# Performance work log

Measured on AMD Instinct MI355X. Metric: run time of the kernel, lower is better.

## Reference

```python
import jax, jax.numpy as jnp
from jax import lax
import numpy as np

D_MODEL = 1024
BATCH = 2
SEQ = 8192
DEPTH = 2
DEC_BATCH = 128
DEC_SEQ = 1
PAST_LEN = 16384

HEAD_DIM = 64
H_A = 8
KV_A = 2
G_A = H_A // KV_A
D_A = H_A * HEAD_DIM
WINDOW = 128
ROT_DIM = HEAD_DIM // 4
ROPE_THETA = 500000.0
G_B = 4
D_B = G_B * HEAD_DIM
CHUNK_B = 128
H_C = 4
DK_C = 64
DV_C = 64
D_C = H_C * DV_C
CHUNK_C = 32
D_MIX = D_A + D_B + D_C
IN_SIZES = (D_A, KV_A * HEAD_DIM, KV_A * HEAD_DIM, D_B, D_B, H_C * DK_C, H_C * DK_C, D_C, D_C)
D_IN = 2304
D_FF = 2816
ALPHA = (2 * DEPTH) ** 0.25
BETA = (8 * DEPTH) ** -0.25
LN_EPS = 1e-5
RMS_EPS = 1e-6
NEG_BIG = -1e30
N_MOD = 9


def layer_norm(x, g, b):
    xf = x.astype(jnp.float32)
    mu = jnp.mean(xf, axis=-1, keepdims=True)
    var = jnp.mean(jnp.square(xf - mu), axis=-1, keepdims=True)
    return ((xf - mu) * lax.rsqrt(var + LN_EPS) * g.astype(jnp.float32) + b.astype(jnp.float32)).astype(x.dtype)


def rms_norm(x, g):
    xf = x.astype(jnp.float32)
    return xf * lax.rsqrt(jnp.mean(jnp.square(xf), axis=-1, keepdims=True) + RMS_EPS) * g.astype(jnp.float32)


def modulate(x, shift, scale):
    return x * (1 + scale) + shift


def post_norm(x, y, gate, g, b):
    return layer_norm(ALPHA * x + (1 + gate) * y, g, b)


def swiglu(h, w_in, w_out):
    a, g = jnp.split(h @ w_in, 2, axis=-1)
    return (jax.nn.silu(g) * a) @ w_out


def rope(x, pos):
    half = ROT_DIM // 2
    inv = ROPE_THETA ** (-jnp.arange(half, dtype=jnp.float32) * 2.0 / ROT_DIM)
    ang = pos.astype(jnp.float32)[:, None] * inv[None, :]
    cos = jnp.cos(ang)[None, :, None, :]
    sin = jnp.sin(ang)[None, :, None, :]
    xr = x[..., :ROT_DIM].astype(jnp.float32)
    x1, x2 = xr[..., :half], xr[..., half:]
    rot = jnp.concatenate([x1 * cos - x2 * sin, x2 * cos + x1 * sin], axis=-1)
    return jnp.concatenate([rot.astype(x.dtype), x[..., ROT_DIM:]], axis=-1)


def sink_probs(s, sink):
    sk = jnp.broadcast_to(sink.astype(jnp.float32).reshape(KV_A, G_A, 1, 1), s.shape[:-1] + (1,))
    return jax.nn.softmax(jnp.concatenate([s, sk], axis=-1), axis=-1)[..., :-1]


def swa_prompt(q, k, v, sink):
    B, T = q.shape[:2]
    nb = T // WINDOW
    qb = q.reshape(B, nb, WINDOW, KV_A, G_A, HEAD_DIM)

    def with_prev(t):
        t = t.reshape(B, nb, WINDOW, KV_A, HEAD_DIM)
        prev = jnp.pad(t, ((0, 0), (1, 0), (0, 0), (0, 0), (0, 0)))[:, :-1]
        return jnp.concatenate([prev, t], axis=2)

    kk, vv = with_prev(k), with_prev(v)
    s = jnp.einsum('bnqkgd,bnskd->bnkgqs', qb, kk, preferred_element_type=jnp.float32) * (HEAD_DIM ** -0.5)
    qi = jnp.arange(WINDOW)[:, None] + WINDOW
    kj = jnp.arange(2 * WINDOW)[None, :]
    band = (kj <= qi) & (qi - kj < WINDOW)
    mask = band[None] & ((jnp.arange(nb)[:, None, None] > 0) | (kj >= WINDOW)[None])
    s = jnp.where(mask[None, :, None, None], s, NEG_BIG)
    p = sink_probs(s, sink)
    o = jnp.einsum('bnkgqs,bnskd->bnqkgd', p.astype(vv.dtype), vv)
    return o.reshape(B, T, D_A)


def swa_sample(q, k, v, sink, k_cache, v_cache):
    B, T = q.shape[:2]
    W = k_cache.shape[1]
    kk = jnp.concatenate([k_cache.astype(k.dtype), k], axis=1)
    vv = jnp.concatenate([v_cache.astype(v.dtype), v], axis=1)
    qpos = PAST_LEN + jnp.arange(T)
    kpos = PAST_LEN - W + jnp.arange(W + T)
    mask = (kpos[None, :] <= qpos[:, None]) & (qpos[:, None] - kpos[None, :] < WINDOW)
    qh = q.reshape(B, T, KV_A, G_A, HEAD_DIM)
    s = jnp.einsum('btkgd,bskd->bkgts', qh, kk, preferred_element_type=jnp.float32) * (HEAD_DIM ** -0.5)
    s = jnp.where(mask, s, NEG_BIG)
    p = sink_probs(s, sink)
    o = jnp.einsum('bkgts,bskd->btkgd', p.astype(vv.dtype), vv)
    return o.reshape(B, T, D_A)


def spatial_gate(u, v, ws, bs):
    B, T = u.shape[:2]
    Tp = -(-T // CHUNK_B) * CHUNK_B
    vp = jnp.pad(v, ((0, 0), (0, Tp - T), (0, 0))).reshape(B, Tp // CHUNK_B, CHUNK_B, G_B, HEAD_DIM)
    causal = jnp.tril(jnp.ones((CHUNK_B, CHUNK_B), dtype=bool))
    wm = jnp.where(causal[None], ws, 0)
    mixed = jnp.einsum('gts,bnsgc->bntgc', wm, vp) + bs.T[None, None, :, :, None]
    mixed = mixed.reshape(B, Tp, D_B)[:, :T]
    return u * mixed


def hgrn2(q, lf, k, i, S0):
    B, T = q.shape[:2]
    L = min(CHUNK_C, T)
    Tp = -(-T // L) * L

    def chunks(t):
        t = jnp.pad(t, ((0, 0), (0, Tp - T), (0, 0), (0, 0)))
        return t.reshape(B, Tp // L, L, H_C, t.shape[-1]).transpose(1, 0, 3, 2, 4)

    causal = jnp.tril(jnp.ones((L, L), dtype=bool))[:, :, None]

    def step(S, xs):
        qc, lfc, kc, ic = xs
        b = jnp.cumsum(lfc, axis=2)
        inter = jnp.einsum('bhtk,bhkv->bhtv', qc * jnp.exp(b), S)
        diff = b[:, :, :, None, :] - b[:, :, None, :, :]
        decay = jnp.where(causal, jnp.exp(jnp.where(causal, diff, 0.0)), 0.0)
        att = jnp.einsum('bhtk,bhsk,bhtsk->bhts', qc, kc, decay)
        o = inter + jnp.einsum('bhts,bhsv->bhtv', att, ic)
        bl = b[:, :, -1]
        S = jnp.exp(bl)[..., None] * S + jnp.einsum('bhsk,bhsv->bhkv', kc * jnp.exp(bl[:, :, None] - b), ic)
        return S, o

    S, o = lax.scan(step, S0, (chunks(q), chunks(lf), chunks(k), chunks(i)))
    o = o.transpose(1, 0, 3, 2, 4).reshape(B, Tp, H_C, DV_C)[:, :T]
    return o, S


def trunk(x, c, positions, k_cache, v_cache, s_cache, w_in, w_out, attn_sinks, gmlp_ln_g, gmlp_ln_b,
          gmlp_ws, gmlp_bs, hgrn_lb, hgrn_norm_g, ffn1_in, ffn1_out, ffn2_in, ffn2_out, ada_w, ada_b,
          ln_g, ln_b):
    sample = k_cache is not None
    B, T = x.shape[:2]
    idx = [int(n) for n in np.cumsum(IN_SIZES)[:-1]]
    P = jax.nn.softmax(hgrn_lb.astype(jnp.float32), axis=0)
    lb_all = jnp.cumsum(P, axis=0) - P[0]
    ks_, vs_, gs_, ss_ = [], [], [], []
    for l in range(DEPTH):
        m = jnp.split((jax.nn.silu(c) @ ada_w[l] + ada_b[l])[:, None, :], N_MOD, axis=-1)
        x = post_norm(x, 0.5 * swiglu(modulate(x, m[0], m[1]), ffn1_in[l], ffn1_out[l]), m[2], ln_g[l, 0], ln_b[l, 0])
        h = modulate(x, m[3], m[4])
        q, k, v, u, gv, cq, cf, ci, cg = jnp.split(h @ w_in[l], idx, axis=-1)
        q = rope(q.reshape(B, T, H_A, HEAD_DIM), positions)
        k = rope(k.reshape(B, T, KV_A, HEAD_DIM), positions)
        v = v.reshape(B, T, KV_A, HEAD_DIM)
        if sample:
            o_a = swa_sample(q, k, v, attn_sinks[l], k_cache[l], v_cache[l])
            ks_.append(k)
            vs_.append(v)
            S0 = s_cache[l].astype(jnp.float32)
        else:
            o_a = swa_prompt(q, k, v, attn_sinks[l])
            wb = min(WINDOW, T)
            ks_.append(k[:, T - wb:])
            vs_.append(v[:, T - wb:])
            S0 = jnp.zeros((B, H_C, DK_C, DV_C), jnp.float32)
        vn = layer_norm(gv, gmlp_ln_g[l], gmlp_ln_b[l])
        o_b = spatial_gate(u, vn, gmlp_ws[l], gmlp_bs[l])
        if sample:
            gs_.append(vn)
        lb = lb_all[l]
        f = lb + (1.0 - lb) * jax.nn.sigmoid(cf.astype(jnp.float32))
        log_f = jnp.log(f).reshape(B, T, H_C, DK_C)
        key_c = (1.0 - f).reshape(B, T, H_C, DK_C)
        o_c, S = hgrn2(cq.reshape(B, T, H_C, DK_C).astype(jnp.float32), log_f, key_c,
                       ci.reshape(B, T, H_C, DV_C).astype(jnp.float32), S0)
        ss_.append(S)
        o_c = rms_norm(o_c, hgrn_norm_g[l]) * jax.nn.silu(cg.reshape(B, T, H_C, DV_C).astype(jnp.float32))
        o_c = o_c.reshape(B, T, D_C).astype(x.dtype)
        mix = jnp.concatenate([o_a, o_b, o_c], axis=-1) @ w_out[l]
        x = post_norm(x, mix, m[5], ln_g[l, 1], ln_b[l, 1])
        x = post_norm(x, 0.5 * swiglu(modulate(x, m[6], m[7]), ffn2_in[l], ffn2_out[l]), m[8], ln_g[l, 2], ln_b[l, 2])
    g_state = jnp.stack(gs_, axis=0) if sample else None
    return x, jnp.stack(ks_, axis=0), jnp.stack(vs_, axis=0), g_state, jnp.stack(ss_, axis=0)


def setup_inputs(seed: int = 0) -> dict:
    key = jax.random.key(seed)
    ks = jax.random.split(key, 26)
    f32 = jnp.float32

    def nrm(k, shape, scale):
        return jax.random.normal(k, shape, f32) * scale

    W_BUF = min(WINDOW, PAST_LEN)
    return {
        'x_prompt': nrm(ks[0], (BATCH, SEQ, D_MODEL), 1.0),
        'x_sample': nrm(ks[1], (DEC_BATCH, DEC_SEQ, D_MODEL), 1.0),
        'cache_k': nrm(ks[2], (DEPTH, DEC_BATCH, W_BUF, KV_A, HEAD_DIM), 1.0),
        'cache_v': nrm(ks[3], (DEPTH, DEC_BATCH, W_BUF, KV_A, HEAD_DIM), 1.0),
        'state_hgrn': nrm(ks[4], (DEPTH, DEC_BATCH, H_C, DK_C, DV_C), 0.5),
        'c_prompt': nrm(ks[5], (BATCH, D_MODEL), 1.0),
        'c_sample': nrm(ks[6], (DEC_BATCH, D_MODEL), 1.0),
        'w_in': nrm(ks[7], (DEPTH, D_MODEL, D_IN), D_MODEL ** -0.5),
        'w_out': nrm(ks[8], (DEPTH, D_MIX, D_MODEL), BETA * D_MIX ** -0.5),
        'attn_sinks': nrm(ks[9], (DEPTH, H_A), 0.5),
        'gmlp_ln_g': 1.0 + nrm(ks[10], (DEPTH, D_B), 0.02),
        'gmlp_ln_b': nrm(ks[11], (DEPTH, D_B), 0.02),
        'gmlp_ws': nrm(ks[12], (DEPTH, G_B, CHUNK_B, CHUNK_B), CHUNK_B ** -0.5),
        'gmlp_bs': 1.0 + nrm(ks[13], (DEPTH, G_B, CHUNK_B), 0.02),
        'hgrn_lb': nrm(ks[14], (DEPTH, H_C * DK_C), 1.0),
        'hgrn_norm_g': 1.0 + nrm(ks[15], (DEPTH, DV_C), 0.02),
        'ffn1_in': nrm(ks[16], (DEPTH, D_MODEL, 2 * D_FF), D_MODEL ** -0.5),
        'ffn1_out': nrm(ks[17], (DEPTH, D_FF, D_MODEL), BETA * D_FF ** -0.5),
        'ffn2_in': nrm(ks[18], (DEPTH, D_MODEL, 2 * D_FF), D_MODEL ** -0.5),
        'ffn2_out': nrm(ks[19], (DEPTH, D_FF, D_MODEL), BETA * D_FF ** -0.5),
        'ada_w': nrm(ks[20], (DEPTH, D_MODEL, N_MOD * D_MODEL), 0.2 * D_MODEL ** -0.5),
        'ada_b': nrm(ks[21], (DEPTH, N_MOD * D_MODEL), 0.02),
        'ln_g': 1.0 + nrm(ks[22], (DEPTH, 3, D_MODEL), 0.02),
        'ln_b': nrm(ks[23], (DEPTH, 3, D_MODEL), 0.02),
    }


def reference(x_prompt, x_sample, cache_k, cache_v, state_hgrn, c_prompt, c_sample, w_in, w_out,
              attn_sinks, gmlp_ln_g, gmlp_ln_b, gmlp_ws, gmlp_bs, hgrn_lb, hgrn_norm_g, ffn1_in,
              ffn1_out, ffn2_in, ffn2_out, ada_w, ada_b, ln_g, ln_b):
    pos_p = jnp.arange(x_prompt.shape[1])
    pos_s = PAST_LEN + jnp.arange(x_sample.shape[1])
    y_prompt, k_win_prompt, v_win_prompt, _, hgrn_state_prompt = trunk(
        x_prompt, c_prompt, pos_p, None, None, None, w_in, w_out, attn_sinks, gmlp_ln_g, gmlp_ln_b,
# ... rest of the reference not shown
```

## Files before the change

### kernel.hip

```cpp
#include <hip/hip_runtime.h>
#include <hip/hip_cooperative_groups.h>
#include <cstdio>
#include <cstdint>
namespace cg = cooperative_groups;

constexpr int DM = 1024, SEQ = 8192, MP = 16384, DECB = 128, MR = MP + DECB, MPAD = 16640;
constexpr int DIN = 2304, DFF = 2816, MODW = 9216, NCROW = 130, DEPTH = 2;
constexpr float ALPHA_F = 1.41421356237f;
__device__ __forceinline__ int crow_of(int r) { return r < MP ? (r >> 13) : (r < MR ? 2 + (r - MP) : 129); }

namespace pg8 {
#define PG8_LAS __attribute__((address_space(3)))
typedef unsigned short bf16_t;
typedef short bf16x8 __attribute__((ext_vector_type(8)));
typedef float f32x4 __attribute__((ext_vector_type(4)));
typedef unsigned u32x4 __attribute__((ext_vector_type(4)));
constexpr int BM = 256, BK = 64, HALF = 128, HTB = HALF * BK * 2  , STAGE_BYTES = 8 * HTB, NXCD = 8, WGM = 8;

__host__ __device__ __forceinline__ int lds_byte(int r, int c) { const int st = (r >> 4) * 2 + (c >> 5), rr = r & 15, cc = c & 31, ob = rr * 64 + cc * 2; return st * 1024 + (ob ^ (((ob >> 9) & 1) << 5)); }
__host__ __device__ __forceinline__ void stage_rc(int b, int& R, int& C) { const int st = b / 1024, sb = b % 1024, swz = sb ^ (((sb >> 9) & 1) << 5); R = (st >> 1) * 16 + swz / 64; C = (st & 1) * 32 + (swz % 64) / 2; }
__host__ __device__ __forceinline__ int perm32(int rho) { const int n = rho >> 4, i = rho & 15; return 8 * (i >> 2) + 4 * n + (i & 3); }

struct Unit { int pm, pn; };
struct Gemm { const bf16_t* A; const bf16_t* Bt; int M, N, K; };
// ... 218 lines not shown
        if constexpr (ALIGN_EPI) { if (wr == 0) PG8_BAR; }
        if (!E.after_drain()) { E(acc, cur, wr, wc, fr, fq); S.done(cur); }
        if (!has_next) break;
#pragma unroll
        for (int a = 0; a < 2; ++a)
#pragma unroll
            for (int b = 0; b < 2; ++b)
#pragma unroll
                for (int m = 0; m < 4; ++m)
#pragma unroll
                    for (int n = 0; n < 2; ++n) acc[a][b][m][n] = (f32x4){0.f, 0.f, 0.f, 0.f};
        cur = nxt; cA = nA; cB = nB; ++ui;
        if constexpr (ALIGN_EPI) { if (wr == 1) PG8_BAR; }
    }
    PG8_WAIT_V(0);
    if constexpr (!ALIGN_EPI) { if (wr == 0) PG8_BAR; }
    PG8_BAR;
    if (E.after_drain()) { E.fused(acc, cur, wr, wc, fr, fq, lds, wid, lane); S.done(cur); }
#undef PG8_SA
#undef PG8_SB
#undef PG8_STAGE
#undef PG8_LDA
#undef PG8_LDB
#undef PG8_MMA
#undef PG8_WAIT_V
#undef PG8_WAIT_L
#undef PG8_BAR
#undef PG8_SCHED
}
}

constexpr size_t MiB = 1u << 20;
constexpr size_t WS_FFIN = 1 * MiB;
constexpr size_t WS_FFOUT = 45 * MiB;
constexpr size_t WS_WIN = 67 * MiB;
constexpr size_t WS_WOUT = 76 * MiB;
constexpr size_t WS_MOD = 80 * MiB;
constexpr size_t WS_ROPE = 90 * MiB;
constexpr size_t WS_H = 91 * MiB;
constexpr size_t WS_ACT = 124 * MiB;
constexpr size_t WS_PROJ = 124 * MiB;
constexpr size_t WS_MIX = 198 * MiB;
constexpr size_t WS_HGS = 297 * MiB;
constexpr size_t WS_HGD = 235 * MiB;
constexpr size_t WS_YS = 236 * MiB;
constexpr size_t WS_ST = 238 * MiB;
constexpr size_t WS_XB = 240 * MiB;
constexpr size_t WS_OL = 273 * MiB;
constexpr size_t WS_QT = 289 * MiB;
constexpr size_t WS_END = 305 * MiB;
constexpr size_t O_Y = 0, O_KWIN = 16908288, O_VWIN = 16973824, O_HSP = 17039360, O_KNEW = 17104896, O_VNEW = 17137664, O_GV = 17170432, O_HSS = 17235968;

constexpr int LDS_BYTES = 147456;
constexpr int NPH = 26;

#define LAS __attribute__((address_space(3)))
typedef unsigned short bf16_t;
typedef short bf16x8 __attribute__((ext_vector_type(8)));
typedef float f32x4 __attribute__((ext_vector_type(4)));
typedef unsigned u32x4 __attribute__((ext_vector_type(4)));
typedef unsigned u32x2 __attribute__((ext_vector_type(2)));

__device__ __forceinline__ float bf2f(unsigned h) { return __uint_as_float(h << 16); }
__device__ __forceinline__ unsigned f2bf(float f) { unsigned u = __float_as_uint(f); return (u + 0x7fffu + ((u >> 16) & 1u)) >> 16; }
__device__ __forceinline__ unsigned pk2(float lo, float hi) { return f2bf(lo) | (f2bf(hi) << 16); }
__device__ __forceinline__ void unpack8(const u32x4 w, float* x) {
    x[0] = __uint_as_float(w.x << 16); x[1] = __uint_as_float(w.x & 0xffff0000u); x[2] = __uint_as_float(w.y << 16); x[3] = __uint_as_float(w.y & 0xffff0000u);
    x[4] = __uint_as_float(w.z << 16); x[5] = __uint_as_float(w.z & 0xffff0000u); x[6] = __uint_as_float(w.w << 16); x[7] = __uint_as_float(w.w & 0xffff0000u);
}
__device__ __forceinline__ u32x4 pack8(const float* x) { u32x4 w; w.x = pk2(x[0], x[1]); w.y = pk2(x[2], x[3]); w.z = pk2(x[4], x[5]); w.w = pk2(x[6], x[7]); return w; }
__device__ __forceinline__ float sigmoid_f(float x) { return 1.0f / (1.0f + __expf(-x)); }
__device__ __forceinline__ float silu2(float x) { return x * __builtin_amdgcn_rcpf(1.0f + __expf(-x)); }
__device__ __forceinline__ float wave_sum(float v) {
#pragma unroll
    for (int o = 1; o < 64; o <<= 1) v += __shfl_xor(v, o);
    return v;
}
__device__ __forceinline__ float wave_max(float v) {
#pragma unroll
    for (int o = 1; o < 64; o <<= 1) v = fmaxf(v, __shfl_xor(v, o));
    return v;
}

struct Args { const float* in[24]; float* out; unsigned char* ws; int ph_lo, ph_hi; };

struct Ctx {
    LAS unsigned char* lds;
    int tid, lane, wave, G, bid;
    const float* const* in;
    float* out; unsigned char* ws;
};
#define IN(i) (C.in[i])
#define WSP(T, off) ((T*)(C.ws + (off)))

__device__ __forceinline__ void transpose_item(const float* W, int K, int N, bf16_t* WT, int k0, int n0, int drow, LAS float* scr, int lane) {
    f32x4 v[16];
    const float* src = W + (size_t)(k0 + (lane >> 4)) * N + n0 + (lane & 15) * 4;
#pragma unroll
    for (int i = 0; i < 16; ++i) v[i] = *(const f32x4*)(src + (size_t)(4 * i) * N);
#pragma unroll
    for (int i = 0; i < 16; ++i) { LAS float* d = scr + (4 * i + (lane >> 4)) * 65 + (lane & 15) * 4; d[0] = v[i].x; d[1] = v[i].y; d[2] = v[i].z; d[3] = v[i].w; }
    asm volatile("s_waitcnt lgkmcnt(0)" ::: "memory");
    const int c = lane & 7;
#pragma unroll
    for (int j = 0; j < 8; ++j) { const int n = (lane >> 3) + 8 * j; const LAS float* s = scr + (8 * c) * 65 + n;
        u32x4 o; o.x = pk2(s[0 * 65], s[1 * 65]); o.y = pk2(s[2 * 65], s[3 * 65]); o.z = pk2(s[4 * 65], s[5 * 65]); o.w = pk2(s[6 * 65], s[7 * 65]);
        *(u32x4*)(WT + (size_t)(drow + n) * K + k0 + 8 * c) = o; }
    asm volatile("s_waitcnt lgkmcnt(0)" ::: "memory");
}
constexpr int N_TR_LAYER = 2 * 16 * 88 + 2 * 44 * 16 + 16 * 36 + 16 * 16;
__device__ __forceinline__ void transpose_dispatch(const Ctx& C, int l, int it) {
    LAS float* scr = (LAS float*)(C.lds + C.wave * 16640);
    constexpr int I_FI = 16 * 88, I_FO = 44 * 16, I_WI = 16 * 36, I_WO = 16 * 16;
    int r = it;
    if (r < 2 * I_FI) { const int f = r / I_FI, q = r % I_FI, mi = l * 2 + f; const int kb = q / 88, nb = q % 88, n0 = nb * 64;
        const int half = n0 >= DFF ? 1 : 0, j0 = n0 - half * DFF, drow = 256 * (j0 >> 7) + 128 * half + (j0 & 127);
        transpose_item(IN(f ? 18 : 16) + (size_t)l * DM * 2 * DFF, DM, 2 * DFF, WSP(bf16_t, WS_FFIN) + (size_t)mi * 2 * DFF * DM, kb * 64, n0, drow, scr, C.lane); return; }
    r -= 2 * I_FI;
    if (r < 2 * I_FO) { const int f = r / I_FO, q = r % I_FO, mi = l * 2 + f; const int kb = q / 16, nb = q % 16;
        transpose_item(IN(f ? 19 : 17) + (size_t)l * DFF * DM, DFF, DM, WSP(bf16_t, WS_FFOUT) + (size_t)mi * DM * DFF, kb * 64, nb * 64, nb * 64, scr, C.lane); return; }
    r -= 2 * I_FO;
    if (r < I_WI) { const int q = r; const int kb = q / 36, nb = q % 36;
        transpose_item(IN(7) + (size_t)l * DM * DIN, DM, DIN, WSP(bf16_t, WS_WIN) + (size_t)l * DIN * DM, kb * 64, nb * 64, nb * 64, scr, C.lane); return; }
    r -= I_WI;
    if (r < I_WO) { const int q = r; const int kb = q / 16, nb = q % 16;
        transpose_item(IN(8) + (size_t)l * DM * DM, DM, DM, WSP(bf16_t, WS_WOUT) + (size_t)l * DM * DM, kb * 64, nb * 64, nb * 64, scr, C.lane); }
}
__device__ __forceinline__ void ada_item(const Ctx& C, int item) {
    LAS bf16_t* As = (LAS bf16_t*)C.lds;
    const int l = item / 72, n0 = (item % 72) * 128 + C.wave * 16, lane = C.lane, fr = lane & 15, fq = lane >> 4;
    const float* W = IN(20) + (size_t)l * DM * MODW + n0 + fr;
    f32x4 acc[9];
#pragma unroll
    for (int i = 0; i < 9; ++i) acc[i] = (f32x4){0.f, 0.f, 0.f, 0.f};
#pragma unroll 1
    for (int kc = 0; kc < 4; ++kc) {
        __syncthreads();
        for (int e = C.tid; e < 144 * 32; e += 512) { const int r = e >> 5, k8 = (e & 31) * 8; u32x4 w = (u32x4){0u, 0u, 0u, 0u};
            if (r < NCROW) { const float* cp = (r < 2 ? IN(5) + (size_t)r * DM : IN(6) + (size_t)(r - 2) * DM) + kc * 256 + k8;
                const f32x4 a = *(const f32x4*)cp, b = *(const f32x4*)(cp + 4);
                w.x = pk2(silu2(a.x), silu2(a.y)); w.y = pk2(silu2(a.z), silu2(a.w)); w.z = pk2(silu2(b.x), silu2(b.y)); w.w = pk2(silu2(b.z), silu2(b.w)); }
            *(LAS u32x4*)(As + r * 264 + k8) = w; }
        __syncthreads();
        const float* Wk = W + (size_t)(kc * 256 + fq * 8) * MODW;
#pragma unroll 4
        for (int ks = 0; ks < 8; ++ks) {
            float bv[8];
#pragma unroll
            for (int j = 0; j < 8; ++j) bv[j] = Wk[(size_t)(ks * 32 + j) * MODW];
            const bf16x8 bf = __builtin_bit_cast(bf16x8, pack8(bv));
#pragma unroll
            for (int mt = 0; mt < 9; ++mt) { const bf16x8 av = *(const LAS bf16x8*)(As + (mt * 16 + fr) * 264 + ks * 32 + fq * 8);
                acc[mt] = __builtin_amdgcn_mfma_f32_16x16x32_bf16(av, bf, acc[mt], 0, 0, 0); }
        }
    }
    const float bias = IN(21)[l * MODW + n0 + fr];
    float* mo = WSP(float, WS_MOD) + (size_t)l * NCROW * MODW + n0 + fr;
#pragma unroll
    for (int mt = 0; mt < 9; ++mt)
#pragma unroll
        for (int i = 0; i < 4; ++i) { const int r = mt * 16 + fq * 4 + i; if (r < NCROW) mo[(size_t)r * MODW] = acc[mt][i] + bias; }
}
__device__ __forceinline__ void phase_prologue(const Ctx& C, int rep = 0) {
    {
        float* rt = WSP(float, WS_ROPE);
        for (int e = C.bid * 512 + C.tid; e < 8193 * 8; e += C.G * 512) {
            const int p = e >> 3, i = e & 7; const int pos = (p == 8192) ? 16384 : p;
            const float invf = exp2f(-(float)i * 2.3664460711655217f);
            const double rev = (double)pos * (double)invf * 0.15915494309189535;
            const float r = (float)((rev - rint(rev)) * 6.283185307179586);
            rt[p * 16 + i] = __cosf(r); rt[p * 16 + 8 + i] = __sinf(r);
        }
    }
    unsigned* ctr = WSP(unsigned, 0) + rep * 64;
    volatile LAS int* sitem = (volatile LAS int*)(C.lds + LDS_BYTES - 16);
    for (;;) {
        __syncthreads();
        if (C.tid == 0) *sitem = (int)atomicAdd(ctr, 1u);
        __syncthreads();
        const int it = *sitem;
        if (it >= 144 + 2 * (N_TR_LAYER / 8)) break;
        if (it < 144) ada_item(C, it); else { const int q = it - 144; transpose_dispatch(C, q / (N_TR_LAYER / 8), (q % (N_TR_LAYER / 8)) * 8 + C.wave); }
    }
}

__device__ __forceinline__ void phase_mod0(const Ctx& C) {
    const int gw = C.bid * 8 + C.wave, NGW = C.G * 8;
    const float* mod = WSP(float, WS_MOD);
#define ROWSRC(r) ((r) < MP ? IN(0) + (size_t)(r) * DM : IN(1) + (size_t)((r) - MP) * DM)
    f32x4 nx[4];
    if (gw < MR) { const float* xs = ROWSRC(gw);
#pragma unroll
        for (int j = 0; j < 4; ++j) nx[j] = *(const f32x4*)(xs + 4 * C.lane + 256 * j); }
    for (int r = gw; r < MR; r += NGW) {
        f32x4 x[4];
#pragma unroll
        for (int j = 0; j < 4; ++j) x[j] = nx[j];
        const int rn = r + NGW;
        if (rn < MR) { const float* xs = ROWSRC(rn);
#pragma unroll
            for (int j = 0; j < 4; ++j) nx[j] = *(const f32x4*)(xs + 4 * C.lane + 256 * j); }
        const float* mp = mod + (size_t)crow_of(r) * MODW;
        bf16_t* ho = WSP(bf16_t, WS_H) + (size_t)r * DM;
#pragma unroll
        for (int j = 0; j < 4; ++j) { const int c = 4 * C.lane + 256 * j;
            const f32x4 sh = *(const f32x4*)(mp + c), sc = *(const f32x4*)(mp + DM + c);
            const f32x4 h = x[j] * (sc + 1.0f) + sh;
            u32x2 w; w.x = pk2(h.x, h.y); w.y = pk2(h.z, h.w); *(u32x2*)(ho + c) = w; }
    }
#undef ROWSRC
}

__device__ __forceinline__ void ln_finish(const Ctx& C, int r, float (&v)[2][8], const f32x4 (&gv)[2][2], const f32x4 (&bv)[2][2], const float* mp, bool last, float* ST) {
    float s = 0.f;
#pragma unroll
    for (int j = 0; j < 2; ++j)
#pragma unroll
        for (int e = 0; e < 8; ++e) s += v[j][e];
    const float mean = wave_sum(s) * (1.0f / DM); float s2 = 0.f;
#pragma unroll
    for (int j = 0; j < 2; ++j)
#pragma unroll
        for (int e = 0; e < 8; ++e) { v[j][e] -= mean; s2 += v[j][e] * v[j][e]; }
    const float rstd = 1.0f / sqrtf(wave_sum(s2) * (1.0f / DM) + 1e-5f);
    if (!last && C.lane == 0) { ST[2 * r] = mean; ST[2 * r + 1] = rstd; }
#pragma unroll
    for (int j = 0; j < 2; ++j) { const int c = 8 * C.lane + 512 * j;
        float y[8];
#pragma unroll
        for (int e = 0; e < 8; ++e) y[e] = v[j][e] * rstd * gv[j][e >> 2][e & 3] + bv[j][e >> 2][e & 3];
        if (last) { float* yo = C.out + (size_t)r * DM + c; *(f32x4*)yo = (f32x4){y[0], y[1], y[2], y[3]}; *(f32x4*)(yo + 4) = (f32x4){y[4], y[5], y[6], y[7]}; }
        else { const f32x4 sh0 = *(const f32x4*)(mp + c), sh1 = *(const f32x4*)(mp + c + 4), sc0 = *(const f32x4*)(mp + DM + c), sc1 = *(const f32x4*)(mp + DM + c + 4);
            float h[8];
#pragma unroll
            for (int e = 0; e < 8; ++e) h[e] = y[e] * ((e < 4 ? sc0[e & 3] : sc1[e & 3]) + 1.0f) + (e < 4 ? sh0[e & 3] : sh1[e & 3]);
            *(u32x4*)(WSP(bf16_t, WS_H) + (size_t)r * DM + c) = pack8(h); }
    }
}
__device__ __forceinline__ void phase_ln(const Ctx& C, int l, int which, int rep = 0) {
    const int gw = C.bid * 8 + C.wave, NGW = C.G * 8;
    const int li = l * 3 + which;
    const float* g = IN(22) + (size_t)li * DM; const float* bb = IN(23) + (size_t)li * DM;
    const bool has_prev = (li > 0), last = (li == 3 * DEPTH - 1);
    const float* pg = IN(22) + (size_t)(has_prev ? li - 1 : 0) * DM; const float* pb = IN(23) + (size_t)(has_prev ? li - 1 : 0) * DM;
    int ml = l, si = (which == 0) ? 3 : 6;
    if (which == 2) { ml = l + 1; si = 0; }
    const float* mod = WSP(float, WS_MOD) + (size_t)(last ? 0 : ml) * NCROW * MODW + (size_t)si * DM;
    const float* gatep = WSP(float, WS_MOD) + (size_t)l * NCROW * MODW + (size_t)(which == 0 ? 2 : which == 1 ? 5 : 8) * DM;
    const float rscale = (which == 1) ? 1.0f : 0.5f;
    float* ST = WSP(float, WS_ST);
    bf16_t* XB = WSP(bf16_t, WS_XB);
    f32x4 gv[2][2], bv[2][2];
#pragma unroll
    for (int j = 0; j < 2; ++j)
#pragma unroll
        for (int q = 0; q < 2; ++q) { gv[j][q] = *(const f32x4*)(g + 8 * C.lane + 512 * j + 4 * q); bv[j][q] = *(const f32x4*)(bb + 8 * C.lane + 512 * j + 4 * q); }
    {
        u32x4 nv[2];
        if (gw < MP) { nv[0] = *(const u32x4*)(XB + (size_t)gw * DM + 8 * C.lane); nv[1] = *(const u32x4*)(XB + (size_t)gw * DM + 8 * C.lane + 512); }
        for (int r = gw; r < MP; r += NGW) {
            float v[2][8]; unpack8(nv[0], v[0]); unpack8(nv[1], v[1]);
            const int rn = r + NGW;
            if (rn < MP) { nv[0] = *(const u32x4*)(XB + (size_t)rn * DM + 8 * C.lane); nv[1] = *(const u32x4*)(XB + (size_t)rn * DM + 8 * C.lane + 512); }
            ln_finish(C, r, v, gv, bv, mod + (size_t)(r >> 13) * MODW, last, ST);
        }
    }
// ... 55 lines not shown
                    for (int e = 0; e < 8; ++e) { const float cs = rc[j][e >> 2][e & 3], sn = rc[j][2 + (e >> 2)][e & 3]; kf[e] = (seg == 0) ? (kf[e] * cs - of[e] * sn) : (kf[e] * cs + of[e] * sn); }
                    kw = pack8(kf); }
                *(LAS u32x4*)(Ks + key * 72 + seg * 8) = kw;
                unpack8(vwv[j], vf);
                const int pk = vperm(key);
#pragma unroll
                for (int e = 0; e < 8; ++e) Vt[(seg * 8 + e) * 264 + pk] = (bf16_t)(__float_as_uint(vf[e]) >> 16);
                if (blk == 63 && key >= 128) {
                    unpack8(kw, kf);
                    const size_t o = ((size_t)((l * 2 + b) * 128 + (key - 128)) * 2 + kvh) * 64 + seg * 8;
                    *(f32x4*)(C.out + O_KWIN + o) = (f32x4){kf[0], kf[1], kf[2], kf[3]}; *(f32x4*)(C.out + O_KWIN + o + 4) = (f32x4){kf[4], kf[5], kf[6], kf[7]};
                    *(f32x4*)(C.out + O_VWIN + o) = (f32x4){vf[0], vf[1], vf[2], vf[3]}; *(f32x4*)(C.out + O_VWIN + o + 4) = (f32x4){vf[4], vf[5], vf[6], vf[7]};
                }
            }
        }
    }
    __syncthreads();
    const int w = C.wave, lane = C.lane, fr = lane & 15, fq = lane >> 4;
    const int hq = kvh * 4 + (w >> 1);
    const float sink = IN(9)[l * 8 + hq];
    bf16_t* MIX = WSP(bf16_t, WS_MIX) + (size_t)b * SEQ * DM;
#pragma unroll
    for (int st = 0; st < 4; ++st) {
        const int isub = (w & 1) * 4 + st; const int t = blk * 128 + isub * 16 + fr;
        u32x4 q0w = qpre0[st]; const u32x4 q1w = qpre1[st];
        {
            float x[8], o[8]; unpack8(q0w, x);
#pragma unroll
            for (int e = 0; e < 8; ++e) o[e] = __shfl_xor(x[e], 16);
            if (fq < 2) {
#pragma unroll
                for (int e = 0; e < 8; ++e) { const float cs = rcs[st][e >> 2][e & 3], sn = rcs[st][2 + (e >> 2)][e & 3]; x[e] = (fq == 0) ? (x[e] * cs - o[e] * sn) : (x[e] * cs + o[e] * sn); }
                q0w = pack8(x);
            }
        }
        const bf16x8 q0 = __builtin_bit_cast(bf16x8, q0w), q1 = __builtin_bit_cast(bf16x8, q1w);
        const int kbase = 32 * (isub >> 1);
        f32x4 s[10];
#pragma unroll
        for (int j = 0; j < 10; ++j) {
            const LAS bf16_t* kp = Ks + (kbase + 16 * j + fr) * 72 + fq * 8;
            const bf16x8 a0 = *(const LAS bf16x8*)kp, a1 = *(const LAS bf16x8*)(kp + 32);
            f32x4 z = (f32x4){0.f, 0.f, 0.f, 0.f};
            z = __builtin_amdgcn_mfma_f32_16x16x32_bf16(a0, q0, z, 0, 0, 0);
            s[j] = __builtin_amdgcn_mfma_f32_16x16x32_bf16(a1, q1, z, 0, 0, 0);
        }
        const int qi = 128 + isub * 16 + fr;
        float mx = sink;
#pragma unroll
        for (int j = 0; j < 10; ++j)
#pragma unroll
            for (int i = 0; i < 4; ++i) { const int kj = kbase + 16 * j + 4 * fq + i;
                const bool valid = (kj <= qi) && (qi - kj < 128) && (blk > 0 || kj >= 128);
                const float v = valid ? s[j][i] * 0.125f : -1e30f; s[j][i] = v; mx = fmaxf(mx, v); }
        mx = fmaxf(mx, __shfl_xor(mx, 16)); mx = fmaxf(mx, __shfl_xor(mx, 32));
        float sum = 0.f;
#pragma unroll
        for (int j = 0; j < 10; ++j)
#pragma unroll
            for (int i = 0; i < 4; ++i) { const float p = __expf(s[j][i] - mx); s[j][i] = p; sum += p; }
        sum += __shfl_xor(sum, 16); sum += __shfl_xor(sum, 32); sum += __expf(sink - mx);
        const float rl = 1.0f / sum;
        f32x4 o[4];
#pragma unroll
        for (int dt = 0; dt < 4; ++dt) o[dt] = (f32x4){0.f, 0.f, 0.f, 0.f};
#pragma unroll
        for (int g = 0; g < 5; ++g) {
            u32x4 pw; pw.x = pk2(s[2 * g][0], s[2 * g][1]); pw.y = pk2(s[2 * g][2], s[2 * g][3]); pw.z = pk2(s[2 * g + 1][0], s[2 * g + 1][1]); pw.w = pk2(s[2 * g + 1][2], s[2 * g + 1][3]);
            const bf16x8 pb = __builtin_bit_cast(bf16x8, pw);
#pragma unroll
            for (int dt = 0; dt < 4; ++dt) {
                const bf16x8 av = *(const LAS bf16x8*)(Vt + (dt * 16 + fr) * 264 + kbase + 32 * g + fq * 8);
                o[dt] = __builtin_amdgcn_mfma_f32_16x16x32_bf16(av, pb, o[dt], 0, 0, 0);
            }
        }
        bf16_t* op = MIX + (size_t)t * DM + hq * 64 + 4 * fq;
#pragma unroll
        for (int dt = 0; dt < 4; ++dt) { u32x2 wv; wv.x = pk2(o[dt][0] * rl, o[dt][1] * rl); wv.y = pk2(o[dt][2] * rl, o[dt][3] * rl); *(u32x2*)(op + dt * 16) = wv; }
    }
}

__device__ __forceinline__ float hgrn_lb(const Ctx& C, int l, int j) { return l == 0 ? 0.f : sigmoid_f(IN(14)[256 + j] - IN(14)[j]); }
typedef float f32x2 __attribute__((ext_vector_type(2)));
#define LDS_BARRIER() asm volatile("s_waitcnt lgkmcnt(0)\n\ts_barrier" ::: "memory")
__device__ __forceinline__ void hgrn_local_item(const Ctx& C, int l, int pair, int xmode = 0) {
    const int hi = C.tid >> 8, tl = C.tid & 255, wl = (C.tid >> 6) & 3;
    const int chain = pair >> 5, chunk = (pair & 31) * 2 + hi, b = chain >> 2, h = chain & 3, t0 = chunk * 128;
    LAS float* base = (LAS float*)C.lds + hi * 12288;
    LAS float* Fs = base; LAS float* Qt = base + 1024; LAS float* Is = base + 2048; LAS float* Qs = base + 3072; LAS float* Ob = base + 4096;
    const int lane = C.lane, kg = lane >> 3, vp = lane & 7, v0 = 16 * wl + 2 * vp;
    float* HS = WSP(float, WS_HGS) + (size_t)(chain * 64 + chunk) * 4096;
    f32x2 Sa[4], Sb2[4], D2[4];
#pragma unroll
    for (int j = 0; j < 4; ++j) { Sa[j] = (f32x2){0.f, 0.f}; Sb2[j] = (f32x2){0.f, 0.f}; D2[j] = (f32x2){1.f, 1.f}; }
    const int tt = tl >> 4, c4 = (tl & 15) * 4;
    f32x4 lbv;
    lbv.x = hgrn_lb(C, l, h * 64 + c4); lbv.y = hgrn_lb(C, l, h * 64 + c4 + 1); lbv.z = hgrn_lb(C, l, h * 64 + c4 + 2); lbv.w = hgrn_lb(C, l, h * 64 + c4 + 3);
    const bf16_t* P = WSP(bf16_t, WS_PROJ) + (size_t)(b * SEQ + t0) * DIN + h * 64 + c4;
    const bool qwriter = (wl == 0 && vp == 0);
    u32x2 pf, pi, pq;
    { const bf16_t* rp = P + (size_t)tt * DIN; pf = *(const u32x2*)(rp + 1536); pi = *(const u32x2*)(rp + 1792); pq = *(const u32x2*)(rp + 1280); }
#define HG_FLUSH(sub_) do { const size_t row = (size_t)(b * SEQ + t0 + (sub_) * 16 + tt); float o0 = 0.f, o1 = 0.f, o2 = 0.f, o3 = 0.f; \
        const LAS float* p0 = Ob + tt * 512 + c4 * 8; \
        _Pragma("unroll") for (int i = 0; i < 8; ++i) { const int c = (i + tl) & 7; const f32x4 pv = *(const LAS f32x4*)(p0 + c * 4); const float sv = (pv.x + pv.y) + (pv.z + pv.w); const int e = c >> 1; \
            o0 += (e == 0) ? sv : 0.f; o1 += (e == 1) ? sv : 0.f; o2 += (e == 2) ? sv : 0.f; o3 += (e == 3) ? sv : 0.f; } \
        *(f32x4*)(WSP(float, WS_OL) + row * 256 + h * 64 + c4) = (f32x4){o0, o1, o2, o3}; \
        const f32x4 qd = *(const LAS f32x4*)(Qt + tt * 64 + c4); u32x2 qw; qw.x = pk2(qd.x, qd.y); qw.y = pk2(qd.z, qd.w); \
        *(u32x2*)(WSP(bf16_t, WS_QT) + row * 256 + h * 64 + c4) = qw; } while (0)
#pragma unroll 1
    for (int sub = 0; sub < 8; ++sub) {
        LDS_BARRIER();
        const u32x2 cpf = pf, cpi = pi, cpq = pq;
        if (sub < 7) { const bf16_t* rp = P + (size_t)((sub + 1) * 16 + tt) * DIN; pf = *(const u32x2*)(rp + 1536); pi = *(const u32x2*)(rp + 1792); pq = *(const u32x2*)(rp + 1280); }
        if (sub > 0 && xmode == 0) HG_FLUSH(sub - 1);
        {
            const float cf[4] = {bf2f(cpf.x & 0xffffu), bf2f(cpf.x >> 16), bf2f(cpf.y & 0xffffu), bf2f(cpf.y >> 16)};
            f32x4 f;
            f.x = lbv.x + (1.0f - lbv.x) * __builtin_amdgcn_rcpf(1.0f + __expf(-cf[0])); f.y = lbv.y + (1.0f - lbv.y) * __builtin_amdgcn_rcpf(1.0f + __expf(-cf[1]));
            f.z = lbv.z + (1.0f - lbv.z) * __builtin_amdgcn_rcpf(1.0f + __expf(-cf[2])); f.w = lbv.w + (1.0f - lbv.w) * __builtin_amdgcn_rcpf(1.0f + __expf(-cf[3]));
            *(LAS f32x4*)(Fs + tt * 64 + c4) = f;
            *(LAS f32x4*)(Is + tt * 64 + c4) = (f32x4){bf2f(cpi.x & 0xffffu), bf2f(cpi.x >> 16), bf2f(cpi.y & 0xffffu), bf2f(cpi.y >> 16)};
            *(LAS f32x4*)(Qs + tt * 64 + c4) = (f32x4){bf2f(cpq.x & 0xffffu), bf2f(cpq.x >> 16), bf2f(cpq.y & 0xffffu), bf2f(cpq.y >> 16)};
        }
        LDS_BARRIER();
        if (xmode != 2) {
            const LAS float* fp = Fs + kg * 8; const LAS float* ip = Is + v0; const LAS float* qp = Qs + kg * 8; LAS float* op = Ob + v0 * 8 + kg; LAS float* qtp = Qt + kg * 8;
            f32x4 fa_n = *(const LAS f32x4*)fp, fb_n = *(const LAS f32x4*)(fp + 4), qa_n = *(const LAS f32x4*)qp, qb_n = *(const LAS f32x4*)(qp + 4); f32x2 iv_n = *(const LAS f32x2*)ip;
#pragma unroll
            for (int t = 0; t < 16; ++t) {
                const f32x4 fa = fa_n, fb = fb_n, qa = qa_n, qb = qb_n; const f32x2 ivv = iv_n;
                if (t < 15) { fa_n = *(const LAS f32x4*)(fp + (t + 1) * 64); fb_n = *(const LAS f32x4*)(fp + (t + 1) * 64 + 4); iv_n = *(const LAS f32x2*)(ip + (t + 1) * 64);
                    qa_n = *(const LAS f32x4*)(qp + (t + 1) * 64); qb_n = *(const LAS f32x4*)(qp + (t + 1) * 64 + 4); }
                const f32x2 ia = (f32x2){ivv.x, ivv.x}, ib = (f32x2){ivv.y, ivv.y};
                Sa[0] = ia + fa.xy * (Sa[0] - ia); Sa[1] = ia + fa.zw * (Sa[1] - ia); Sa[2] = ia + fb.xy * (Sa[2] - ia); Sa[3] = ia + fb.zw * (Sa[3] - ia);
                Sb2[0] = ib + fa.xy * (Sb2[0] - ib); Sb2[1] = ib + fa.zw * (Sb2[1] - ib); Sb2[2] = ib + fb.xy * (Sb2[2] - ib); Sb2[3] = ib + fb.zw * (Sb2[3] - ib);
                D2[0] *= fa.xy; D2[1] *= fa.zw; D2[2] *= fb.xy; D2[3] *= fb.zw;
                const f32x2 oa = qa.xy * Sa[0] + qa.zw * Sa[1] + qb.xy * Sa[2] + qb.zw * Sa[3];
                const f32x2 ob = qa.xy * Sb2[0] + qa.zw * Sb2[1] + qb.xy * Sb2[2] + qb.zw * Sb2[3];
                op[t * 512] = oa.x + oa.y; op[t * 512 + 8] = ob.x + ob.y;
                if (qwriter) { const f32x2 q0 = qa.xy * D2[0], q1 = qa.zw * D2[1], q2 = qb.xy * D2[2], q3 = qb.zw * D2[3];
                    *(LAS f32x4*)(qtp + t * 64) = (f32x4){q0.x, q0.y, q1.x, q1.y}; *(LAS f32x4*)(qtp + t * 64 + 4) = (f32x4){q2.x, q2.y, q3.x, q3.y}; }
            }
        }
    }
    LDS_BARRIER();
    if (xmode == 0) HG_FLUSH(7);
#undef HG_FLUSH
    if (xmode != 0) return;
#pragma unroll
    for (int j = 0; j < 4; ++j) { float* p0 = HS + (kg * 8 + 2 * j) * 64 + v0; *(f32x2*)p0 = (f32x2){Sa[j].x, Sb2[j].x}; *(f32x2*)(p0 + 64) = (f32x2){Sa[j].y, Sb2[j].y}; }
    if (qwriter) {
        float* HD = WSP(float, WS_HGD) + (size_t)(chain * 64 + chunk) * 64 + kg * 8;
#pragma unroll
        for (int j = 0; j < 4; ++j) { HD[2 * j] = D2[j].x; HD[2 * j + 1] = D2[j].y; }
    }
}
__device__ __forceinline__ void hgrn_corr_item(const Ctx& C, int l, int pair) {
    const int hi = C.tid >> 8, tl = C.tid & 255, wl = (C.tid >> 6) & 3;
    const int chain = pair >> 5, chunk = (pair & 31) * 2 + hi, b = chain >> 2, h = chain & 3, t0 = chunk * 128;
    LAS bf16_t* Sb = (LAS bf16_t*)C.lds + hi * (64 * 72);
    const float* HS = WSP(float, WS_HGS) + (size_t)(chain * 64 + chunk) * 4096;
    const int lane = C.lane, fr = lane & 15, fq = lane >> 4;
    const size_t row0 = (size_t)(b * SEQ + t0 + wl * 32);
    u32x4 qa[2][2];
#pragma unroll
    for (int mt = 0; mt < 2; ++mt)
#pragma unroll
// ... 249 lines not shown

#define FRESH_CTX(C2, C) Ctx C2 = (C); { int z2_; asm volatile("s_mov_b32 %0, 0" : "=s"(z2_)); C2.ws = (C).ws + z2_; C2.out = (C).out + z2_; C2.in = (C).in + z2_; }
#ifndef XMODE
#define XMODE 0
#endif
__device__ __forceinline__ void phase_mix1(const Ctx& C, int l, int rep = 0) {
    if (!rep) for (int it = C.bid; it < 256; it += C.G) { FRESH_CTX(C2, C); attn_prompt_item(C2, l, it); }
    for (int it = C.bid; it < 256; it += C.G) { FRESH_CTX(C2, C); hgrn_local_item(C2, l, it, rep ? XMODE : 0); }
}
__device__ __forceinline__ void phase_mix2(const Ctx& C, int l, int rep = 0) {
    if (rep == 0) hgrn_scan(C, l);
#ifndef T_AS
#define T_AS 1
#define T_GP 1
#define T_HS 1
#define T_GS 1
#endif
    if (T_AS) for (int it = C.bid; it < 128; it += C.G) attn_sample_item(C, l, it);
    if (T_GP) for (int it = C.bid; it < 512; it += C.G) { FRESH_CTX(C2, C); gmlp_prompt_item(C2, l, it); }
    if (T_HS) for (int it = (C.bid + 128) % C.G; it < 64; it += C.G) hgrn_sample_wave(C, l, it * 8 + C.wave);
    if (T_GS) for (int it = (C.bid + 64) % C.G; it < 16; it += C.G) gmlp_sample_wave(C, l, it * 8 + C.wave);
}
__device__ __forceinline__ void phase_mix3(const Ctx& C, int l) {
    for (int it = C.bid; it < 256; it += C.G) { FRESH_CTX(C2, C); hgrn_corr_item(C2, l, it); }
}

#define XB_TMO      128
#define XB_XCNT(j)  (256  + 64 * (j))
#define XB_XSUB(j)  (1280 + 64 * (j))
#define XB_XGEN(j)  (2304 + 64 * (j))
#define XB_TOP      3328
#define XB_TOPGEN   3392
#define XCD_BAR_WORDS 3456
#define XB_SPIN_CAP (1u << 18)

__device__ __forceinline__ unsigned xb_ld(unsigned* p)              { return __hip_atomic_load(p, __ATOMIC_RELAXED, __HIP_MEMORY_SCOPE_AGENT); }
__device__ __forceinline__ unsigned xb_add(unsigned* p, unsigned v) { return __hip_atomic_fetch_add(p, v, __ATOMIC_RELAXED, __HIP_MEMORY_SCOPE_AGENT); }
__device__ __forceinline__ unsigned xb_xcc_id() { return (unsigned)__builtin_amdgcn_s_getreg((3 << 11) | 20) & 0xFu; }
#define XB_SPIN(cond, bar) do { unsigned _sp = 0; while (cond) { __builtin_amdgcn_s_sleep(1); \
    if ((++_sp & 255u) == 0u) { if (xb_ld(&(bar)[XB_TMO])) break; if (_sp > XB_SPIN_CAP) { atomicAdd(&(bar)[XB_TMO], 1u); break; } } } } while (0)

struct XcdBarrier {
    unsigned* bar; unsigned x;
    volatile LAS unsigned* st;
};

__device__ __forceinline__ XcdBarrier xcd_barrier_post(unsigned* bar, volatile LAS unsigned* st) {
    XcdBarrier b; b.bar = bar; b.x = xb_xcc_id(); b.st = st;
    if (threadIdx.x == 0) (void)xb_add(&bar[XB_XCNT(b.x)], 1u);
    return b;
}
__device__ __forceinline__ void xcd_barrier_complete(unsigned* bar, unsigned x, unsigned& nloc, unsigned& nx) {
    const unsigned G = gridDim.x * gridDim.y * gridDim.z;
    unsigned sum, cnt, mine, sp = 0u;
    for (;;) {
        sum = 0u; cnt = 0u; mine = 0u;
#pragma unroll
        for (unsigned j = 0; j < 16; ++j) { const unsigned c = xb_ld(&bar[XB_XCNT(j)]); sum += c; cnt += (c > 0u) ? 1u : 0u; mine = (j == x) ? c : mine; }
        if (sum == G) break;
        __builtin_amdgcn_s_sleep(1);
        if ((++sp & 255u) == 0u) { if (xb_ld(&bar[XB_TMO])) break; if (sp > XB_SPIN_CAP) { atomicAdd(&bar[XB_TMO], 1u); break; } }
    }
    nloc = mine > 0u ? mine : 1u; nx = cnt > 0u ? cnt : 1u;
}

__device__ __forceinline__ void xcd_barrier(const XcdBarrier& b) {
    asm volatile("s_waitcnt vmcnt(0)" ::: "memory");
    __syncthreads();
    if (threadIdx.x == 0) {
        unsigned* bar = b.bar;
        __builtin_amdgcn_s_waitcnt(0);
        unsigned nloc = b.st[0], nx = b.st[1];
        if (nloc == 0u) { xcd_barrier_complete(bar, b.x, nloc, nx); b.st[0] = nloc; b.st[1] = nx; }
        const unsigned old = xb_add(&bar[XB_XSUB(b.x)], 1u);
        const unsigned gen = old / nloc;
        if (old + 1u == (gen + 1u) * nloc) {
            __builtin_amdgcn_fence(__ATOMIC_RELEASE, "agent");
            asm volatile("s_waitcnt vmcnt(0)" ::: "memory");
            const unsigned og = xb_add(&bar[XB_TOP], 1u);
            const unsigned tg = og / nx;
            if (og + 1u == (tg + 1u) * nx) xb_add(&bar[XB_TOPGEN], 1u);
            else XB_SPIN(xb_ld(&bar[XB_TOPGEN]) == tg, bar);
            __builtin_amdgcn_fence(__ATOMIC_ACQUIRE, "agent");
            asm volatile("s_waitcnt vmcnt(0)" ::: "memory");
        } else {
            XB_SPIN(xb_ld(&bar[XB_TOPGEN]) == gen, bar);
            __builtin_amdgcn_fence(__ATOMIC_ACQUIRE, "agent");
            asm volatile("s_waitcnt vmcnt(0)" ::: "memory");
        }
    }
    __syncthreads();
}

#ifndef T_PRO
#define T_PRO 1
#endif
#ifndef T_G1
#define T_G1 1
#endif
#ifndef T_G2
#define T_G2 1
#endif
#ifndef T_G3
#define T_G3 1
#endif
#ifndef T_M1
#define T_M1 1
#endif
#ifndef T_M2
#define T_M2 1
#endif
#ifndef T_M3
#define T_M3 1
#endif
__global__ void __launch_bounds__(512, 2) mega_fwd(Args args) {
    extern __shared__ __attribute__((aligned(16))) unsigned char lds[];
    Ctx C;
    C.lds = (LAS unsigned char*)lds; C.tid = threadIdx.x; C.lane = C.tid & 63; C.wave = __builtin_amdgcn_readfirstlane(C.tid >> 6);
    C.G = gridDim.x; C.bid = blockIdx.x; C.in = args.in; C.out = args.out; C.ws = args.ws;
    cg::grid_group grid = cg::this_grid();
    volatile LAS unsigned* bst = (volatile LAS unsigned*)(C.lds + LDS_BYTES - 64);
    if (C.tid < 2) bst[C.tid] = 0u;
    __syncthreads();
    const XcdBarrier xbar = xcd_barrier_post((unsigned*)(args.ws + 16384), bst);
    const Ctx C0 = C;
#ifndef XDUP
#define XDUP (-1)
#endif
#ifndef XDUPN
#define XDUPN 1
#endif
    for (int pi_ = args.ph_lo; pi_ < args.ph_hi + (XDUP >= 0 ? XDUPN : 0); ++pi_) {
        int ph = pi_, XR_ = 0;
        if (XDUP >= 0 && pi_ >= XDUP) { const int o_ = pi_ - XDUP; if (o_ < 2 * XDUPN) { ph = XDUP + (o_ >> 1); XR_ = o_ & 1; } else ph = pi_ - XDUPN; }
        {
            int z_; int t_ = C0.tid;
            asm volatile("s_mov_b32 %0, 0" : "=s"(z_)); asm volatile("" : "+v"(t_));
            C.ws = C0.ws + z_; C.out = C0.out + z_; C.in = C0.in + z_; C.tid = t_; C.lane = t_ & 63;
        }
        if (ph == 0) { if (T_PRO) phase_prologue(C, XR_); }
        else if (ph == 1) phase_mod0(C);
        else {
            const int l = (ph - 2) / 12, s = (ph - 2) % 12;
            if (T_G1 && (s == 0 || s == 9 || s == 1 || s == 10 || s == 7 || s == 3)) {
                const int f2 = (s >= 9) ? 1 : 0, mi = l * 2 + f2;
                pg8::Gemm g; pg8::EpiMulti E; E.O = nullptr; E.ldc = 0; E.X = nullptr; E.Xw = nullptr; E.gate = nullptr; E.scale = 0.f; E.Xf = nullptr; E.ST = nullptr; E.pg = nullptr; E.pb = nullptr;
                { const int li = l * 3 + (s == 1 ? 0 : s == 7 ? 1 : 2);
                  if (s == 1 || s == 7 || s == 10) { if (li == 0) E.Xf = IN(0); else { E.ST = WSP(float, WS_ST); E.pg = IN(22) + (size_t)(li - 1) * DM; E.pb = IN(23) + (size_t)(li - 1) * DM; } } }
                if (s == 0 || s == 9) {
                    g = pg8::Gemm{WSP(pg8::bf16_t, WS_H), WSP(pg8::bf16_t, WS_FFIN) + (size_t)mi * 2 * DFF * DM, MPAD, 2 * DFF, DM};
                    E.mode = 0; E.O = WSP(pg8::bf16_t, WS_ACT); E.ldc = DFF;
                } else if (s == 1 || s == 10) {
                    g = pg8::Gemm{WSP(pg8::bf16_t, WS_ACT), WSP(pg8::bf16_t, WS_FFOUT) + (size_t)mi * DM * DFF, MP, DM, DFF};
                    E.mode = 2; E.X = WSP(pg8::bf16_t, WS_XB); E.gate = WSP(float, WS_MOD) + (size_t)l * NCROW * MODW + (size_t)(s == 1 ? 2 : 8) * DM; E.scale = 0.5f;
                } else if (s == 7) {
                    g = pg8::Gemm{WSP(pg8::bf16_t, WS_MIX), WSP(pg8::bf16_t, WS_WOUT) + (size_t)l * DM * DM, MP, DM, DM};
                    E.mode = 2; E.X = WSP(pg8::bf16_t, WS_XB); E.gate = WSP(float, WS_MOD) + (size_t)l * NCROW * MODW + (size_t)5 * DM; E.scale = 1.0f;
                } else {
                    g = pg8::Gemm{WSP(pg8::bf16_t, WS_H), WSP(pg8::bf16_t, WS_WIN) + (size_t)l * DIN * DM, MPAD, DIN, DM};
                    E.mode = 1; E.O = WSP(pg8::bf16_t, WS_PROJ); E.ldc = DIN;
                }
                E.Xw = XR_ ? (pg8::bf16_t*)(C.ws + 273 * MiB) : E.X;
                pg8::StaticOrder S; S.init(g.M, g.N, C.G, C.bid);
                pg8::gemm_phase<pg8::EpiMulti, pg8::StaticOrder, true, true>(C.lds, g, S, E);
                if (E.mode == 2) sample_gemm(C, g.A + (size_t)MP * g.K, g.K, g.Bt);
            } else if (s == 2) phase_ln(C, l, 0, XR_);
            else if (s == 8) phase_ln(C, l, 1, XR_);
            else if (s == 11) phase_ln(C, l, 2, (l == 1) ? 0 : XR_);
            else if (s == 4) { if (T_M1) phase_mix1(C, l, XR_); }
// ... 36 lines not shown
```

Before: 1.853 ms.

## Double-buffer weight transpose loads and spin on per-XCD barrier generation

The prologue's weight-transpose work queue now fetches the next item's global loads into a second register buffer before finishing the current item's LDS transpose and store. This overlaps global load latency with the LDS work, at the cost of more registers. Separately, the hierarchical barrier now has the last arriver in each XCD bump a per-XCD generation counter. Non-leader blocks spin on that local counter instead of the single global top counter, which reduces contention on one cache line.

```diff
diff --git a/kernel.hip b/kernel.hip
--- a/kernel.hip
+++ b/kernel.hip
@@ -324,6 +324,8 @@
     return v;
 }
 
+#define LDS_BARRIER() asm volatile("s_waitcnt lgkmcnt(0)\n\ts_barrier" ::: "memory")
+
 struct Args { const float* in[24]; float* out; unsigned char* ws; int ph_lo, ph_hi; };
 
 struct Ctx {
@@ -335,38 +337,38 @@
 #define IN(i) (C.in[i])
 #define WSP(T, off) ((T*)(C.ws + (off)))
 
-__device__ __forceinline__ void transpose_item(const float* W, int K, int N, bf16_t* WT, int k0, int n0, int drow, LAS float* scr, int lane) {
-    f32x4 v[16];
-    const float* src = W + (size_t)(k0 + (lane >> 4)) * N + n0 + (lane & 15) * 4;
-#pragma unroll
-    for (int i = 0; i < 16; ++i) v[i] = *(const f32x4*)(src + (size_t)(4 * i) * N);
-#pragma unroll
-    for (int i = 0; i < 16; ++i) { LAS float* d = scr + (4 * i + (lane >> 4)) * 65 + (lane & 15) * 4; d[0] = v[i].x; d[1] = v[i].y; d[2] = v[i].z; d[3] = v[i].w; }
+struct TrD { const float* src; size_t ld; bf16_t* dst; int K; };
+__device__ __forceinline__ void tr_load(f32x4 (&v)[16], const TrD& d) {
+#pragma unroll
+    for (int i = 0; i < 16; ++i) v[i] = *(const f32x4*)(d.src + (size_t)(4 * i) * d.ld);
+}
+__device__ __forceinline__ void tr_finish(const f32x4 (&v)[16], const TrD& d, LAS float* scr, int lane) {
+#pragma unroll
+    for (int i = 0; i < 16; ++i) { LAS float* p = scr + (4 * i + (lane >> 4)) * 65 + (lane & 15) * 4; p[0] = v[i].x; p[1] = v[i].y; p[2] = v[i].z; p[3] = v[i].w; }
     asm volatile("s_waitcnt lgkmcnt(0)" ::: "memory");
     const int c = lane & 7;
 #pragma unroll
     for (int j = 0; j < 8; ++j) { const int n = (lane >> 3) + 8 * j; const LAS float* s = scr + (8 * c) * 65 + n;
         u32x4 o; o.x = pk2(s[0 * 65], s[1 * 65]); o.y = pk2(s[2 * 65], s[3 * 65]); o.z = pk2(s[4 * 65], s[5 * 65]); o.w = pk2(s[6 * 65], s[7 * 65]);
-        *(u32x4*)(WT + (size_t)(drow + n) * K + k0 + 8 * c) = o; }
+        *(u32x4*)(d.dst + (size_t)n * d.K + 8 * c) = o; }
     asm volatile("s_waitcnt lgkmcnt(0)" ::: "memory");
 }
 constexpr int N_TR_LAYER = 2 * 16 * 88 + 2 * 44 * 16 + 16 * 36 + 16 * 16;
-__device__ __forceinline__ void transpose_dispatch(const Ctx& C, int l, int it) {
-    LAS float* scr = (LAS float*)(C.lds + C.wave * 16640);
-    constexpr int I_FI = 16 * 88, I_FO = 44 * 16, I_WI = 16 * 36, I_WO = 16 * 16;
+__device__ __forceinline__ TrD tr_desc(const Ctx& C, int l, int it) {
+    constexpr int I_FI = 16 * 88, I_FO = 44 * 16, I_WI = 16 * 36;
+    const float* W; bf16_t* WT; int K, N, k0, n0, drow;
     int r = it;
-    if (r < 2 * I_FI) { const int f = r / I_FI, q = r % I_FI, mi = l * 2 + f; const int kb = q / 88, nb = q % 88, n0 = nb * 64;
-        const int half = n0 >= DFF ? 1 : 0, j0 = n0 - half * DFF, drow = 256 * (j0 >> 7) + 128 * half + (j0 & 127);
-        transpose_item(IN(f ? 18 : 16) + (size_t)l * DM * 2 * DFF, DM, 2 * DFF, WSP(bf16_t, WS_FFIN) + (size_t)mi * 2 * DFF * DM, kb * 64, n0, drow, scr, C.lane); return; }
-    r -= 2 * I_FI;
-    if (r < 2 * I_FO) { const int f = r / I_FO, q = r % I_FO, mi = l * 2 + f; const int kb = q / 16, nb = q % 16;
-        transpose_item(IN(f ? 19 : 17) + (size_t)l * DFF * DM, DFF, DM, WSP(bf16_t, WS_FFOUT) + (size_t)mi * DM * DFF, kb * 64, nb * 64, nb * 64, scr, C.lane); return; }
-    r -= 2 * I_FO;
-    if (r < I_WI) { const int q = r; const int kb = q / 36, nb = q % 36;
-        transpose_item(IN(7) + (size_t)l * DM * DIN, DM, DIN, WSP(bf16_t, WS_WIN) + (size_t)l * DIN * DM, kb * 64, nb * 64, nb * 64, scr, C.lane); return; }
-    r -= I_WI;
-    if (r < I_WO) { const int q = r; const int kb = q / 16, nb = q % 16;
-        transpose_item(IN(8) + (size_t)l * DM * DM, DM, DM, WSP(bf16_t, WS_WOUT) + (size_t)l * DM * DM, kb * 64, nb * 64, nb * 64, scr, C.lane); }
+    if (r < 2 * I_FI) { const int f = r / I_FI, q = r % I_FI, mi = l * 2 + f; const int kb = q / 88, nb = q % 88; n0 = nb * 64;
+        const int half = n0 >= DFF ? 1 : 0, j0 = n0 - half * DFF; drow = 256 * (j0 >> 7) + 128 * half + (j0 & 127);
+        W = IN(f ? 18 : 16) + (size_t)l * DM * 2 * DFF; K = DM; N = 2 * DFF; WT = WSP(bf16_t, WS_FFIN) + (size_t)mi * 2 * DFF * DM; k0 = kb * 64; }
+    else if (r < 2 * I_FI + 2 * I_FO) { r -= 2 * I_FI; const int f = r / I_FO, q = r % I_FO, mi = l * 2 + f; const int kb = q / 16, nb = q % 16;
+        W = IN(f ? 19 : 17) + (size_t)l * DFF * DM; K = DFF; N = DM; WT = WSP(bf16_t, WS_FFOUT) + (size_t)mi * DM * DFF; k0 = kb * 64; n0 = nb * 64; drow = n0; }
+    else if (r < 2 * I_FI + 2 * I_FO + I_WI) { r -= 2 * I_FI + 2 * I_FO; const int kb = r / 36, nb = r % 36;
+        W = IN(7) + (size_t)l * DM * DIN; K = DM; N = DIN; WT = WSP(bf16_t, WS_WIN) + (size_t)l * DIN * DM; k0 = kb * 64; n0 = nb * 64; drow = n0; }
+    else { r -= 2 * I_FI + 2 * I_FO + I_WI; const int kb = r / 16, nb = r % 16;
+        W = IN(8) + (size_t)l * DM * DM; K = DM; N = DM; WT = WSP(bf16_t, WS_WOUT) + (size_t)l * DM * DM; k0 = kb * 64; n0 = nb * 64; drow = n0; }
+    TrD d; d.src = W + (size_t)(k0 + (C.lane >> 4)) * N + n0 + (C.lane & 15) * 4; d.ld = (size_t)N; d.dst = WT + (size_t)drow * K + k0; d.K = K;
+    return d;
 }
 __device__ __forceinline__ void ada_item(const Ctx& C, int item) {
     LAS bf16_t* As = (LAS bf16_t*)C.lds;
@@ -416,14 +418,26 @@
     }
     unsigned* ctr = WSP(unsigned, 0) + rep * 64;
     volatile LAS int* sitem = (volatile LAS int*)(C.lds + LDS_BYTES - 16);
-    for (;;) {
-        __syncthreads();
-        if (C.tid == 0) *sitem = (int)atomicAdd(ctr, 1u);
-        __syncthreads();
-        const int it = *sitem;
-        if (it >= 144 + 2 * (N_TR_LAYER / 8)) break;
-        if (it < 144) ada_item(C, it); else { const int q = it - 144; transpose_dispatch(C, q / (N_TR_LAYER / 8), (q % (N_TR_LAYER / 8)) * 8 + C.wave); }
-    }
+    constexpr int N_ITEMS = 144 + 2 * (N_TR_LAYER / 8);
+#define Q_FETCH(var) do { LDS_BARRIER(); if (C.tid == 0) *sitem = (int)atomicAdd(ctr, 1u); LDS_BARRIER(); var = *sitem; } while (0)
+#define Q_DESC(it_) tr_desc(C, ((it_) - 144) / (N_TR_LAYER / 8), (((it_) - 144) % (N_TR_LAYER / 8)) * 8 + C.wave)
+    int it; Q_FETCH(it);
+    while (it < 144) { ada_item(C, it); Q_FETCH(it); }
+    LAS float* scr = (LAS float*)(C.lds + C.wave * 16640);
+    f32x4 va[16], vb[16]; TrD da, db;
+    if (it < N_ITEMS) { da = Q_DESC(it); tr_load(va, da); }
+    while (it < N_ITEMS) {
+        int nxt; Q_FETCH(nxt);
+        if (nxt < N_ITEMS) { db = Q_DESC(nxt); tr_load(vb, db); }
+        tr_finish(va, da, scr, C.lane);
+        it = nxt; if (it >= N_ITEMS) break;
+        Q_FETCH(nxt);
+        if (nxt < N_ITEMS) { da = Q_DESC(nxt); tr_load(va, da); }
+        tr_finish(vb, db, scr, C.lane);
+        it = nxt;
+    }
+#undef Q_FETCH
+#undef Q_DESC
 }
 
 __device__ __forceinline__ void phase_mod0(const Ctx& C) {
@@ -645,7 +659,6 @@
 
 __device__ __forceinline__ float hgrn_lb(const Ctx& C, int l, int j) { return l == 0 ? 0.f : sigmoid_f(IN(14)[256 + j] - IN(14)[j]); }
 typedef float f32x2 __attribute__((ext_vector_type(2)));
-#define LDS_BARRIER() asm volatile("s_waitcnt lgkmcnt(0)\n\ts_barrier" ::: "memory")
 __device__ __forceinline__ void hgrn_local_item(const Ctx& C, int l, int pair, int xmode = 0) {
     const int hi = C.tid >> 8, tl = C.tid & 255, wl = (C.tid >> 6) & 3;
     const int chain = pair >> 5, chunk = (pair & 31) * 2 + hi, b = chain >> 2, h = chain & 3, t0 = chunk * 128;
@@ -1061,9 +1074,10 @@
             if (og + 1u == (tg + 1u) * nx) xb_add(&bar[XB_TOPGEN], 1u);
             else XB_SPIN(xb_ld(&bar[XB_TOPGEN]) == tg, bar);
             __builtin_amdgcn_fence(__ATOMIC_ACQUIRE, "agent");
+            xb_add(&bar[XB_XGEN(b.x)], 1u);
             asm volatile("s_waitcnt vmcnt(0)" ::: "memory");
         } else {
-            XB_SPIN(xb_ld(&bar[XB_TOPGEN]) == gen, bar);
+            XB_SPIN(xb_ld(&bar[XB_XGEN(b.x)]) == gen, bar);
             __builtin_amdgcn_fence(__ATOMIC_ACQUIRE, "agent");
             asm volatile("s_waitcnt vmcnt(0)" ::: "memory");
         }
```

After: 1.846 ms. About the same (-0.4%).
